# Performance work log

Hardware: AMD Instinct MI355X
Metric: run time of the kernel (lower is better)

The kernel has to match this reference:

```python
import math
import jax
import jax.numpy as jnp
from jax import lax

D_MODEL = 1024
BATCH = 4
SEQ = 4096
DEPTH = 4
DEC_BATCH = 128
DEC_SEQ = 4
PAST_LEN = 8192

BRANCH_WIDTH = D_MODEL
N_BRANCH = 4
SSD_D_INNER = BRANCH_WIDTH
SSD_HEAD_DIM = 64
SSD_HEADS = SSD_D_INNER // SSD_HEAD_DIM
SSD_GROUPS = 4
SSD_STATE = 64
SSD_CONV = 4
SSD_CHUNK = 128
SSD_CONV_DIM = SSD_D_INNER + 2 * SSD_GROUPS * SSD_STATE
SC_WIDTH = BRANCH_WIDTH
SC_CONV = 3
ATTN_HEAD_DIM = 64
ATTN_HEADS = BRANCH_WIDTH // ATTN_HEAD_DIM
ATTN_KV_HEADS = 4
ATTN_GROUP = ATTN_HEADS // ATTN_KV_HEADS
WINDOW = 128
GM_WIDTH = BRANCH_WIDTH
GM_GROUPS = 8
GM_CHUNK = 128
D_FF = 2816
FFN_CONV = 3
EPS = 1e-6

IN_SIZES = (SSD_D_INNER, SSD_CONV_DIM, SSD_HEADS, 3 * SC_WIDTH, ATTN_HEADS * ATTN_HEAD_DIM,
            ATTN_KV_HEADS * ATTN_HEAD_DIM, ATTN_KV_HEADS * ATTN_HEAD_DIM, 2 * GM_WIDTH, N_BRANCH * D_MODEL)
IN_OFFSETS = tuple(sum(IN_SIZES[:i + 1]) for i in range(len(IN_SIZES) - 1))
D_IN = sum(IN_SIZES)


def rmsnorm(x, g):
    xf = x.astype(jnp.float32)
    xf = xf * lax.rsqrt(jnp.mean(xf * xf, axis=-1, keepdims=True) + EPS)
    return (xf * g.astype(jnp.float32)).astype(x.dtype)


def layernorm(x, g, b):
    xf = x.astype(jnp.float32)
    xc = xf - jnp.mean(xf, axis=-1, keepdims=True)
    xf = xc * lax.rsqrt(jnp.mean(xc * xc, axis=-1, keepdims=True) + EPS)
    return (xf * g.astype(jnp.float32) + b.astype(jnp.float32)).astype(x.dtype)


def causal_dwconv(x, w, prev, b=None):
    K = w.shape[0]
    L = x.shape[1]
    xp = jnp.concatenate([prev.astype(x.dtype), x], axis=1)
    y = xp[:, 0:L] * w[0]
    for j in range(1, K):
        y = y + xp[:, j:j + L] * w[j]
    if b is not None:
        y = y + b
    return y, xp[:, L:]


def ssd_scan(xdt, dtA, Bm, Cm, s0):
    f32 = jnp.float32
    b, l, h, p = xdt.shape
    g, n = Bm.shape[2], Bm.shape[3]
    r = h // g
    T = min(SSD_CHUNK, l)
    c = l // T
    X = xdt.astype(f32).reshape(b, c, T, g, r, p)
    Bc = Bm.astype(f32).reshape(b, c, T, g, n)
    Cc = Cm.astype(f32).reshape(b, c, T, g, n)
    A_cs = jnp.cumsum(dtA.astype(f32).reshape(b, c, T, g, r), axis=2)
    diff = A_cs[:, :, :, None] - A_cs[:, :, None, :]
    causal = jnp.tril(jnp.ones((T, T), dtype=bool))[None, None, :, :, None, None]
    Lmat = jnp.exp(jnp.where(causal, diff, -jnp.inf))
    CB = jnp.einsum('bctgn,bcsgn->bctsg', Cc, Bc)
    y_diag = jnp.einsum('bctsgr,bcsgrp->bctgrp', CB[..., None] * Lmat, X)
    decay_s = jnp.exp(A_cs[:, :, -1:] - A_cs)
    states = jnp.einsum('bcsgn,bcsgr,bcsgrp->bcgrpn', Bc, decay_s, X)
    chunk_decay = jnp.exp(A_cs[:, :, -1])

    def step(S, inp):
        st, dec = inp
        return S * dec[..., None, None] + st, S

    S0 = s0.astype(f32).reshape(b, g, r, p, n)
    S_fin, S_in = lax.scan(step, S0, (jnp.moveaxis(states, 1, 0), jnp.moveaxis(chunk_decay, 1, 0)))
    S_in = jnp.moveaxis(S_in, 0, 1)
    y_off = jnp.einsum('bctgn,bcgrpn,bctgr->bctgrp', Cc, S_in, jnp.exp(A_cs))
    y = (y_diag + y_off).reshape(b, l, h, p)
    return y, S_fin.reshape(b, h, p, n)


def ssd_mixer(z, xbc, dtr, conv_prev, ssm_prev, conv_w, conv_b, dt_bias, a_log, d_skip, norm_g):
    f32 = jnp.float32
    b, l = xbc.shape[:2]
    xbc, conv_new = causal_dwconv(xbc, conv_w, conv_prev, conv_b)
    xbc = jax.nn.silu(xbc)
    xs, Bm, Cm = jnp.split(xbc, [SSD_D_INNER, SSD_D_INNER + SSD_GROUPS * SSD_STATE], axis=-1)
    xh = xs.reshape(b, l, SSD_HEADS, SSD_HEAD_DIM).astype(f32)
    Bm = Bm.reshape(b, l, SSD_GROUPS, SSD_STATE)
    Cm = Cm.reshape(b, l, SSD_GROUPS, SSD_STATE)
    dt = jax.nn.softplus(dtr.astype(f32) + dt_bias.astype(f32))
    A = -jnp.exp(a_log.astype(f32))
    y, s_new = ssd_scan(xh * dt[..., None], dt * A, Bm, Cm, ssm_prev)
    y = y + xh * d_skip.astype(f32)[:, None]
    y = y.reshape(b, l, SSD_D_INNER) * jax.nn.silu(z.astype(f32))
    yg = y.reshape(b, l, SSD_GROUPS, SSD_D_INNER // SSD_GROUPS)
    yg = yg * lax.rsqrt(jnp.mean(yg * yg, axis=-1, keepdims=True) + EPS)
    y = yg.reshape(b, l, SSD_D_INNER) * norm_g.astype(f32)
    return y.astype(z.dtype), conv_new, s_new.astype(ssm_prev.dtype)


def shortconv_mixer(bcx, conv_prev, conv_w):
    Bg, Cg, xs = jnp.split(bcx, 3, axis=-1)
    y, conv_new = causal_dwconv(Cg * xs, conv_w, conv_prev)
    return Bg * y, conv_new


def alibi_slopes():
    return 2.0 ** (-8.0 * jnp.arange(1, ATTN_HEADS + 1, dtype=jnp.float32) / ATTN_HEADS)


def attn_core(q, k, v, dist, valid, sinks):
    f32 = jnp.float32
    slopes = alibi_slopes().reshape(ATTN_KV_HEADS, ATTN_GROUP)[:, :, None, None]
    s = jnp.einsum('bnqhgd,bnkhd->bnhgqk', q.astype(f32), k.astype(f32)) * (ATTN_HEAD_DIM ** -0.5)
    s = s - slopes * dist[:, None, None]
    s = jnp.where(valid[:, None, None], s, -jnp.inf)
    sink = sinks.astype(f32).reshape(ATTN_KV_HEADS, ATTN_GROUP)[:, :, None, None]
    m = jnp.maximum(jnp.max(s, axis=-1, keepdims=True), sink)
    pr = jnp.exp(s - m)
    pr = pr / (jnp.sum(pr, axis=-1, keepdims=True) + jnp.exp(sink - m))
    return jnp.einsum('bnhgqk,bnkhd->bnqhgd', pr, v.astype(f32))


def swa_prompt(q, k, v, sinks):
    b, l = q.shape[:2]
    nb = l // WINDOW
    qb = q.reshape(b, nb, WINDOW, ATTN_KV_HEADS, ATTN_GROUP, ATTN_HEAD_DIM)
    kb = k.reshape(b, nb, WINDOW, ATTN_KV_HEADS, ATTN_HEAD_DIM)
    vb = v.reshape(b, nb, WINDOW, ATTN_KV_HEADS, ATTN_HEAD_DIM)
    pad = ((0, 0), (1, 0), (0, 0), (0, 0), (0, 0))
    kk = jnp.concatenate([jnp.pad(kb, pad)[:, :-1], kb], axis=2)
    vv = jnp.concatenate([jnp.pad(vb, pad)[:, :-1], vb], axis=2)
    qpos = jnp.arange(WINDOW)
    kpos = jnp.arange(2 * WINDOW) - WINDOW
    dist = qpos[:, None] - kpos[None, :]
    band = (dist >= 0) & (dist <= WINDOW)
    blk = jnp.arange(nb)
    valid = band[None] & ((blk[:, None, None] > 0) | (kpos[None, None, :] >= 0))
    o = attn_core(qb, kk, vv, dist[None].astype(jnp.float32), valid, sinks)
    nbuf = min(WINDOW, l)
    return o.reshape(b, l, ATTN_HEADS * ATTN_HEAD_DIM).astype(q.dtype), k[:, l - nbuf:], v[:, l - nbuf:]


def swa_sample(q, k, v, k_buf, v_buf, sinks):
    b, l = q.shape[:2]
    nbuf = k_buf.shape[1]
    kk = jnp.concatenate([k_buf.astype(k.dtype), k], axis=1)
    vv = jnp.concatenate([v_buf.astype(v.dtype), v], axis=1)
    dist = (nbuf + jnp.arange(l))[:, None] - jnp.arange(nbuf + l)[None, :]
    valid = (dist >= 0) & (dist <= WINDOW)
    o = attn_core(q[:, None], kk[:, None], vv[:, None], dist[None].astype(jnp.float32), valid[None], sinks)
    return o.reshape(b, l, ATTN_HEADS * ATTN_HEAD_DIM).astype(q.dtype), kk[:, l:], vv[:, l:]


def gmlp_mixer(uv, ln_g, ln_b, w_s, b_s):
    uv = jax.nn.gelu(uv)
    u, v = jnp.split(uv, 2, axis=-1)
    v = layernorm(v, ln_g, ln_b)
    b, l = v.shape[:2]
    T = min(GM_CHUNK, l)
    c = l // T
    vg = v.reshape(b, c, T, GM_GROUPS, GM_WIDTH // GM_GROUPS)
    W = jnp.tril(w_s[:, :T, :T])
    mixed = jnp.einsum('gts,bcsgf->bctgf', W, vg) + b_s[:, :T].T[None, None, :, :, None]
    return u * mixed.reshape(b, l, GM_WIDTH).astype(u.dtype), v


def conv_ffn(h, conv_prev, w_up, conv_w, conv_b, w_down):
    up, conv_new = causal_dwconv(h @ w_up, conv_w, conv_prev, conv_b)
    a, g = jnp.split(up, 2, axis=-1)
    return (jax.nn.silu(a) * g) @ w_down, conv_new


def run_group(x, c, is_prompt, ssm_st, ssd_conv_st, sc_conv_st, k_st, v_st, ffn_conv_st,
              w_ada, b_ada, g_norm_mix, w_in, ssd_conv_w, ssd_conv_b, ssd_dt_bias, ssd_a_log, ssd_d,
              ssd_norm_g, sc_conv_w, attn_sinks, gm_ln_g, gm_ln_b, gm_w_s, gm_b_s, w_branch, w_o,
              g_norm_ffn, ffn_w_up, ffn_conv_w, ffn_conv_b, ffn_w_down, g_final):
    b, l = x.shape[:2]
    dtp = x.dtype
    new = [[] for _ in range(6 if is_prompt else 7)]
    for i in range(DEPTH):
        mod = (jax.nn.silu(c) @ w_ada[i] + b_ada[i])[:, None, :]
        sh1, sc1, ga1, sh2, sc2, ga2 = jnp.split(mod, 6, axis=-1)
        h = rmsnorm(x, g_norm_mix[i]) * (1 + sc1) + sh1
        z, xbc, dtr, bcx, q, k, v, uv, gates = jnp.split(h @ w_in[i], IN_OFFSETS, axis=-1)
        if is_prompt:
            ssm0 = jnp.zeros((b, SSD_HEADS, SSD_HEAD_DIM, SSD_STATE), dtp)
            ssdc0 = jnp.zeros((b, SSD_CONV - 1, SSD_CONV_DIM), dtp)
            scc0 = jnp.zeros((b, SC_CONV - 1, SC_WIDTH), dtp)
            ffc0 = jnp.zeros((b, FFN_CONV - 1, 2 * D_FF), dtp)
        else:
            ssm0, ssdc0, scc0, ffc0 = ssm_st[i], ssd_conv_st[i], sc_conv_st[i], ffn_conv_st[i]
        ya, ssdc1, ssm1 = ssd_mixer(z, xbc, dtr, ssdc0, ssm0, ssd_conv_w[i], ssd_conv_b[i],
                                    ssd_dt_bias[i], ssd_a_log[i], ssd_d[i], ssd_norm_g[i])
        yb, scc1 = shortconv_mixer(bcx, scc0, sc_conv_w[i])
        q = q.reshape(b, l, ATTN_KV_HEADS, ATTN_GROUP, ATTN_HEAD_DIM)
        k = k.reshape(b, l, ATTN_KV_HEADS, ATTN_HEAD_DIM)
        v = v.reshape(b, l, ATTN_KV_HEADS, ATTN_HEAD_DIM)
        if is_prompt:
            yc, k1, v1 = swa_prompt(q, k, v, attn_sinks[i])
        else:
            yc, k1, v1 = swa_sample(q, k, v, k_st[i], v_st[i], attn_sinks[i])
# ... rest of the reference not shown
```

## Files before the change

### kernel.hip

```cpp
#include <hip/hip_runtime.h>
#include <hip/hip_cooperative_groups.h>
#include <cstdio>
namespace cg = cooperative_groups;

typedef unsigned short bf16_t;
typedef short bf16x8 __attribute__((ext_vector_type(8)));
typedef float f32x4 __attribute__((ext_vector_type(4)));
typedef unsigned u32x4 __attribute__((ext_vector_type(4)));
typedef unsigned u32x2 __attribute__((ext_vector_type(2)));
#define LAS __attribute__((address_space(3)))

constexpr int NTOK = 16896, NPR = 16384;
constexpr int LDP = 13568;
constexpr int C_Z = 0, C_XBC = 1024, C_DTR = 2560, C_BCX = 2576, C_Q = 5648, C_K = 6672, C_V = 6928, C_UV = 7184, C_GATE = 9232, C_END = 13328;
constexpr int NCOND = 132;
constexpr float EPSF = 1e-6f;

constexpr size_t WS_WIN = 0;
constexpr size_t WS_WBR = WS_WIN + (size_t)4 * 13568 * 1024 * 2;
constexpr size_t WS_WO = WS_WBR + (size_t)16 * 1024 * 1024 * 2;
constexpr size_t WS_WUP = WS_WO + (size_t)4 * 1024 * 1024 * 2;
constexpr size_t WS_WDN = WS_WUP + (size_t)4 * 5632 * 1024 * 2;
constexpr size_t WS_WADA = WS_WDN + (size_t)4 * 1024 * 2816 * 2;
constexpr size_t WS_CACT = WS_WADA + (size_t)4 * 6144 * 1024 * 2;
constexpr size_t WS_MOD = WS_CACT + (size_t)256 * 1024 * 2;
constexpr size_t WS_H = WS_MOD + (size_t)4 * NCOND * 6144 * 4;
constexpr size_t WS_MSUM = WS_H + (size_t)NTOK * 1024 * 2;
constexpr size_t WS_PROJ = WS_MSUM + (size_t)NTOK * 1024 * 4;
constexpr size_t WS_END = WS_PROJ + (size_t)NTOK * LDP * 2;
constexpr size_t WS_BAR = WS_END;
constexpr size_t WS_SSDST = WS_WADA;
constexpr size_t WS_SSDDEC = WS_WADA + (size_t)4 * 32 * 16 * 4096 * 4;
constexpr size_t UP_BYTES = (size_t)NTOK * 5632 * 2;

constexpr size_t O_YP = 0, O_YS = 16777216, O_PSSM = O_YS + 524288, O_PSSDC = O_PSSM + 1048576, O_PSCC = O_PSSDC + 73728,
                 O_PK = O_PSCC + 32768, O_PV = O_PK + 524288, O_PFFC = O_PV + 524288, O_SSSM = O_PFFC + 180224,
                 O_SSSDC = O_SSSM + 33554432, O_SSCC = O_SSSDC + 2359296, O_SK = O_SSCC + 1048576, O_SV = O_SK + 16777216,
                 O_SFFC = O_SV + 16777216, O_SGMV = O_SFFC + 5767168, O_END = O_SGMV + 2097152;

struct Params { const float* in[34]; float* out; unsigned char* ws; int ph_lo, ph_hi; };

constexpr int LDS_BYTES = 155648;

__device__ __forceinline__ float bf2f(bf16_t v) { return __uint_as_float((unsigned)v << 16); }
__device__ __forceinline__ float bflo(unsigned v) { return __uint_as_float(v << 16); }
__device__ __forceinline__ float bfhi(unsigned v) { return __uint_as_float(v & 0xffff0000u); }
__device__ __forceinline__ unsigned pk2(float lo, float hi) { unsigned r; asm("v_cvt_pk_bf16_f32 %0, %1, %2" : "=v"(r) : "v"(lo), "v"(hi)); return r; }
__device__ __forceinline__ bf16_t f2bf(float f) { return (bf16_t)(pk2(f, 0.f) & 0xffffu); }
__device__ __forceinline__ float shx(float v, int o, int lane) { return __int_as_float(__builtin_amdgcn_ds_bpermute((lane ^ o) << 2, __float_as_int(v))); }
__device__ __forceinline__ float wave_sum(float v, int lane) {
#pragma unroll
    for (int o = 32; o > 0; o >>= 1) v += shx(v, o, lane);
    return v;
}
__device__ __forceinline__ int otid() { int t = threadIdx.x; asm volatile("" : "+v"(t)); return t; }
__device__ __forceinline__ float sigmoidf_(float x) { return 1.f / (1.f + __expf(-x)); }
__device__ __forceinline__ float siluf_(float x) { return x / (1.f + __expf(-x)); }
__device__ __forceinline__ float geluf_(float x) { const float u = 0.7978845608f * (x + 0.044715f * x * x * x); return x / (1.f + __expf(-2.f * u)); }
__device__ __forceinline__ float softplusf_(float x) { return fmaxf(x, 0.f) + log1pf(__expf(-fabsf(x))); }
__device__ __forceinline__ float silu_fast(float x) { return x * __builtin_amdgcn_rcpf(1.f + __expf(-x)); }
__device__ __forceinline__ float sigmoid_fast(float x) { return __builtin_amdgcn_rcpf(1.f + __expf(-x)); }
__device__ __forceinline__ float gelu_fast(float x) { const float u = 0.7978845608f * (x + 0.044715f * x * x * x); return x * __builtin_amdgcn_rcpf(1.f + __expf(-2.f * u)); }
__device__ __forceinline__ int cond_row(int r) { return r < NPR ? (r >> 12) : 4 + ((r - NPR) >> 2); }
__device__ __forceinline__ int seq_start(int r) { return r < NPR ? (r & ~4095) : NPR + ((r - NPR) & ~3); }

constexpr int BM = 256, BK = 64, HALF = 128, HTB = HALF * BK * 2;
__device__ __forceinline__ int lds_byte(int r, int c) { const int st = (r >> 4) * 2 + (c >> 5), rr = r & 15, cc = c & 31, ob = rr * 64 + cc * 2; return st * 1024 + (ob ^ (((ob >> 9) & 1) << 5)); }
__device__ __forceinline__ void stage_rc(int b, int& R, int& C) { const int st = b / 1024, sb = b % 1024, swz = sb ^ (((sb >> 9) & 1) << 5); R = (st >> 1) * 16 + swz / 64; C = (st & 1) * 32 + (swz % 64) / 2; }
__device__ __forceinline__ int perm32(int rho) { const int n = rho >> 4, i = rho & 15; return 8 * (i >> 2) + 4 * n + (i & 3); }

struct Unit { int pm, pn, z; };
struct Gemm { const bf16_t* A; const bf16_t* Bt; int lda, ldb, K, nM, nN; int ao0, ao1, ao2, ao3; size_t zB; };
__device__ __forceinline__ int gemm_aofs(const Gemm& g, int z) { return z == 0 ? g.ao0 : (z == 1 ? g.ao1 : (z == 2 ? g.ao2 : g.ao3)); }

template <int ZN> __device__ __forceinline__ bool unit_next(const Gemm& g, int i, Unit& u) {
    const int tile = i / ZN; u.z = i - tile * ZN;
    const long L = (long)tile * gridDim.x + blockIdx.x; const int nwg = g.nM * g.nN; if (L >= nwg) return false;
    int wgid = (int)L; { const int q = nwg / 8, r = nwg % 8, xcd = wgid % 8, off = wgid / 8; wgid = (xcd < r ? xcd * (q + 1) : r * (q + 1) + (xcd - r) * q) + off; }
    const int nig = 8 * g.nN, gid = wgid / nig, fm = gid * 8, gsz = (g.nM - fm) < 8 ? (g.nM - fm) : 8;
    u.pm = fm + ((wgid % nig) % gsz); u.pn = (wgid % nig) / gsz; return true;
}

template <class Epi, int ZN>
__device__ __forceinline__ void gemm_phase(LAS unsigned char* lds, const Gemm g, const Epi& E) {
    const int tid = otid(), wid = __builtin_amdgcn_readfirstlane(tid >> 6), lane = tid & 63, wr = wid >> 2, wc = wid & 3, fr = lane & 15, fq = lane >> 4;
    const int K = g.K, nt = K / BK;
    unsigned voffA[2], voffB[2];
#pragma unroll
    for (int i = 0; i < 2; ++i) { int R, C; stage_rc(tid * 16 + i * 8192, R, C); const int Rb = Epi::PERM ? ((R & ~31) + perm32(R & 31)) : R;
        voffA[i] = (unsigned)(R * g.lda + C) * 2u; voffB[i] = (unsigned)(Rb * g.ldb + C) * 2u; }
    const size_t kstep = (size_t)(BK * 2);
    const size_t hstepA = (size_t)HALF * g.lda * 2, hstepB = (size_t)HALF * g.ldb * 2;
    const size_t tstepA = 2 * hstepA, tstepB = 2 * hstepB;
    const unsigned ldsw = (unsigned)wid * 1024u;
    const int aoff = lds_byte(wr * 64 + fr, fq * 8), boff = lds_byte(wc * 32 + fr, fq * 8);
#define PG8_SA(b, h) (((b) * 2 + (h)) * HTB)
#define PG8_SB(b, h) ((4 + (b) * 2 + (h)) * HTB)
#define PG8_STAGE(bufoff, gbase, voff) do { _Pragma("unroll") for (int _i = 0; _i < 2; ++_i) \
        __builtin_amdgcn_global_load_lds((const unsigned*)((const char*)(gbase) + (voff)[_i]), (LAS unsigned*)(lds + (bufoff) + ldsw + _i * 8192), 16, 0, 0); } while (0)
#define PG8_LDA(dst, b, h) do { _Pragma("unroll") for (int m = 0; m < 4; ++m) _Pragma("unroll") for (int k = 0; k < 2; ++k) dst[m][k] = *(const LAS bf16x8*)(lds + PG8_SA(b, h) + aoff + m * 2048 + k * 1024); } while (0)
#define PG8_LDB(dst, b, h) do { _Pragma("unroll") for (int n = 0; n < 2; ++n) _Pragma("unroll") for (int k = 0; k < 2; ++k) dst[n][k] = *(const LAS bf16x8*)(lds + PG8_SB(b, h) + boff + n * 2048 + k * 1024); } while (0)
#define PG8_MMA(ai, bj, At, Bt) do { __builtin_amdgcn_s_setprio(1); _Pragma("unroll") for (int m = 0; m < 4; ++m) _Pragma("unroll") for (int n = 0; n < 2; ++n) _Pragma("unroll") for (int k = 0; k < 2; ++k) \
        acc[ai][bj][m][n] = __builtin_amdgcn_mfma_f32_16x16x32_bf16(Bt[n][k], At[m][k], acc[ai][bj][m][n], 0, 0, 0); __builtin_amdgcn_s_setprio(0); } while (0)
#define PG8_WAIT_V(n) asm volatile("s_waitcnt vmcnt(" #n ")" ::: "memory")
#define PG8_WAIT_L(n) asm volatile("s_waitcnt lgkmcnt(" #n ")" ::: "memory")
#define PG8_BAR __builtin_amdgcn_s_barrier()
#define PG8_SCHED __builtin_amdgcn_sched_barrier(0)
    Unit cur, nxt; int ui = 0;
    if (!unit_next<ZN>(g, 0, cur)) return;
    f32x4 acc[2][2][4][2];
#pragma unroll
    for (int a = 0; a < 2; ++a)
#pragma unroll
        for (int b = 0; b < 2; ++b)
#pragma unroll
            for (int m = 0; m < 4; ++m)
#pragma unroll
                for (int n = 0; n < 2; ++n) acc[a][b][m][n] = (f32x4){0.f, 0.f, 0.f, 0.f};
    bf16x8 At[4][2], B0[2][2], B1[2][2];
    const char* cA = (const char*)g.A + (size_t)cur.pm * tstepA + (size_t)gemm_aofs(g, cur.z) * 2;
    const char* cB = (const char*)g.Bt + (size_t)cur.pn * tstepB + (size_t)cur.z * g.zB * 2;
    PG8_WAIT_V(0);
    PG8_STAGE(PG8_SB(0, 0), cB, voffB); PG8_STAGE(PG8_SA(0, 0), cA, voffA); PG8_STAGE(PG8_SB(0, 1), cB + hstepB, voffB); PG8_STAGE(PG8_SA(0, 1), cA + hstepA, voffA);
    if (wr == 1) PG8_BAR;
    PG8_WAIT_V(4); PG8_BAR;
    PG8_STAGE(PG8_SB(1, 0), cB + kstep, voffB); PG8_STAGE(PG8_SA(1, 0), cA + kstep, voffA); PG8_STAGE(PG8_SB(1, 1), cB + hstepB + kstep, voffB);
    PG8_WAIT_V(6); PG8_BAR;
    for (;;) {
        const bool has_next = unit_next<ZN>(g, ui + 1, nxt);
        const char* nA = has_next ? (const char*)g.A + (size_t)nxt.pm * tstepA + (size_t)gemm_aofs(g, nxt.z) * 2 : cA;
        const char* nB = has_next ? (const char*)g.Bt + (size_t)nxt.pn * tstepB + (size_t)nxt.z * g.zB * 2 : cB;
        for (int t = 0; t < nt; t += 2) {
            const bool last = (t == nt - 2);
            const char* a1 = cA + (size_t)(t + 1) * kstep;
            const char* a2 = last ? nA : cA + (size_t)(t + 2) * kstep; const char* b2 = last ? nB : cB + (size_t)(t + 2) * kstep;
            const char* a3 = a2 + kstep; const char* b3 = b2 + kstep;
            PG8_LDB(B0, 0, 0); PG8_SCHED; PG8_LDA(At, 0, 0); PG8_STAGE(PG8_SA(1, 1), a1 + hstepA, voffA);
            PG8_WAIT_L(8); PG8_BAR; PG8_WAIT_L(0); PG8_MMA(0, 0, At, B0); PG8_BAR; PG8_SCHED;
            PG8_LDB(B1, 0, 1); PG8_STAGE(PG8_SB(0, 0), b2, voffB);
            PG8_BAR; PG8_WAIT_L(0); PG8_MMA(0, 1, At, B1); PG8_BAR;
// ... 18 lines not shown
            for (int b = 0; b < 2; ++b)
#pragma unroll
                for (int m = 0; m < 4; ++m)
#pragma unroll
                    for (int n = 0; n < 2; ++n) acc[a][b][m][n] = (f32x4){0.f, 0.f, 0.f, 0.f};
        cur = nxt; cA = nA; cB = nB; ++ui;
    }
    PG8_WAIT_V(0);
    if (wr == 0) PG8_BAR;
    PG8_BAR;
#undef PG8_SA
#undef PG8_SB
#undef PG8_STAGE
#undef PG8_LDA
#undef PG8_LDB
#undef PG8_MMA
#undef PG8_WAIT_V
#undef PG8_WAIT_L
#undef PG8_BAR
#undef PG8_SCHED
}

struct EpiMod {
    static constexpr bool PERM = false;
    float* mod; const float* bada;
    __device__ __forceinline__ void operator()(const f32x4 (&acc)[2][2][4][2], const Unit& u, int wr, int wc, int fr, int fq) const {
        f32x4 bv[2][2];
#pragma unroll
        for (int bj = 0; bj < 2; ++bj)
#pragma unroll
            for (int n = 0; n < 2; ++n) bv[bj][n] = *(const f32x4*)(bada + u.pn * BM + bj * HALF + wc * 32 + n * 16 + fq * 4);
#pragma unroll
        for (int ai = 0; ai < 2; ++ai)
#pragma unroll
            for (int m = 0; m < 4; ++m) { const int r = u.pm * BM + ai * HALF + wr * 64 + m * 16 + fr; if (r >= NCOND) continue;
#pragma unroll
                for (int bj = 0; bj < 2; ++bj)
#pragma unroll
                    for (int n = 0; n < 2; ++n) { const int c = u.pn * BM + bj * HALF + wc * 32 + n * 16 + fq * 4; const int layer = c / 6144, cc = c - layer * 6144;
                        *(f32x4*)(mod + ((size_t)(layer * NCOND + r)) * 6144 + cc) = acc[ai][bj][m][n] + bv[bj][n]; } }
    }
};
struct EpiProj {
    static constexpr bool PERM = true;
    bf16_t* O;
    __device__ __forceinline__ void operator()(const f32x4 (&acc)[2][2][4][2], const Unit& u, int wr, int wc, int fr, int fq) const {
#pragma unroll
        for (int bj = 0; bj < 2; ++bj) { const int c = u.pn * BM + bj * HALF + wc * 32 + fq * 8; const int mode = (c >= C_GATE) ? 2 : (c >= C_UV ? 1 : 0);
#pragma unroll
            for (int ai = 0; ai < 2; ++ai)
#pragma unroll
                for (int m = 0; m < 4; ++m) { const int r = u.pm * BM + ai * HALF + wr * 64 + m * 16 + fr;
                    float v[8];
#pragma unroll
                    for (int i = 0; i < 8; ++i) { float x = acc[ai][bj][m][i >> 2][i & 3]; v[i] = mode == 2 ? sigmoid_fast(x) : (mode == 1 ? gelu_fast(x) : x); }
                    u32x4 o; o[0] = pk2(v[0], v[1]); o[1] = pk2(v[2], v[3]); o[2] = pk2(v[4], v[5]); o[3] = pk2(v[6], v[7]);
                    *(u32x4*)(O + (size_t)r * LDP + c) = o; } }
    }
};
struct EpiUp {
    static constexpr bool PERM = true;
    bf16_t* O;
    __device__ __forceinline__ void operator()(const f32x4 (&acc)[2][2][4][2], const Unit& u, int wr, int wc, int fr, int fq) const {
#pragma unroll
        for (int bj = 0; bj < 2; ++bj) { const int c = u.pn * BM + bj * HALF + wc * 32 + fq * 8;
#pragma unroll
            for (int ai = 0; ai < 2; ++ai)
#pragma unroll
                for (int m = 0; m < 4; ++m) { const int r = u.pm * BM + ai * HALF + wr * 64 + m * 16 + fr;
                    const f32x4 a = acc[ai][bj][m][0], b = acc[ai][bj][m][1];
                    u32x4 o; o[0] = pk2(a[0], a[1]); o[1] = pk2(a[2], a[3]); o[2] = pk2(b[0], b[1]); o[3] = pk2(b[2], b[3]);
                    *(u32x4*)(O + (size_t)r * 5632 + c) = o; } }
    }
};
struct EpiBranch {
    static constexpr bool PERM = true;
    const bf16_t* proj; float* msum; bf16_t* merged;
    __device__ __forceinline__ void operator()(const f32x4 (&acc)[2][2][4][2], const Unit& u, int wr, int wc, int fr, int fq) const {
        const int z = u.z;
#pragma unroll
        for (int bj = 0; bj < 2; ++bj) { const int c = u.pn * BM + bj * HALF + wc * 32 + fq * 8;
#pragma unroll
            for (int ai = 0; ai < 2; ++ai) {
                u32x4 gt[4]; f32x4 s0[4], s1[4];
#pragma unroll
                for (int m = 0; m < 4; ++m) { const int r = u.pm * BM + ai * HALF + wr * 64 + m * 16 + fr;
                    gt[m] = *(const u32x4*)(proj + (size_t)r * LDP + C_GATE + z * 1024 + c);
                    s0[m] = (f32x4){0.f, 0.f, 0.f, 0.f}; s1[m] = s0[m];
                    if (z > 0) { const float* mp = msum + (size_t)r * 1024 + c; s0[m] = *(const f32x4*)mp; s1[m] = *(const f32x4*)(mp + 4); } }
#pragma unroll
                for (int m = 0; m < 4; ++m) { const int r = u.pm * BM + ai * HALF + wr * 64 + m * 16 + fr; float* mp = msum + (size_t)r * 1024 + c;
                    const f32x4 a = acc[ai][bj][m][0], b = acc[ai][bj][m][1]; const u32x4 gv = gt[m]; f32x4 t0 = s0[m], t1 = s1[m];
                    t0[0] += bflo(gv[0]) * a[0]; t0[1] += bfhi(gv[0]) * a[1]; t0[2] += bflo(gv[1]) * a[2]; t0[3] += bfhi(gv[1]) * a[3];
                    t1[0] += bflo(gv[2]) * b[0]; t1[1] += bfhi(gv[2]) * b[1]; t1[2] += bflo(gv[3]) * b[2]; t1[3] += bfhi(gv[3]) * b[3];
                    if (z < 3) { *(f32x4*)mp = t0; *(f32x4*)(mp + 4) = t1; }
                    else { u32x4 o; o[0] = pk2(t0[0], t0[1]); o[1] = pk2(t0[2], t0[3]); o[2] = pk2(t1[0], t1[1]); o[3] = pk2(t1[2], t1[3]);
                        *(u32x4*)(merged + (size_t)r * 1024 + c) = o; } } } }
    }
};
struct EpiResid {
    static constexpr bool PERM = false;
    const float* xin_p; const float* xin_s; float* xout; const float* ga;
    __device__ __forceinline__ void operator()(const f32x4 (&acc)[2][2][4][2], const Unit& u, int wr, int wc, int fr, int fq) const {
        const float* gr = ga + (size_t)(u.pm >> 4) * 6144;
        f32x4 gv[2][2];
#pragma unroll
        for (int bj = 0; bj < 2; ++bj)
#pragma unroll
            for (int n = 0; n < 2; ++n) gv[bj][n] = *(const f32x4*)(gr + u.pn * BM + bj * HALF + wc * 32 + n * 16 + fq * 4);
#pragma unroll
        for (int am = 0; am < 4; ++am) { const int ai = am >> 1, m0 = (am & 1) * 2;
            f32x4 xv[2][2][2];
#pragma unroll
            for (int mm = 0; mm < 2; ++mm) { const int r = u.pm * BM + ai * HALF + wr * 64 + (m0 + mm) * 16 + fr;
#pragma unroll
                for (int bj = 0; bj < 2; ++bj)
#pragma unroll
                    for (int n = 0; n < 2; ++n) xv[mm][bj][n] = *(const f32x4*)(xin_p + (size_t)r * 1024 + u.pn * BM + bj * HALF + wc * 32 + n * 16 + fq * 4); }
#pragma unroll
            for (int mm = 0; mm < 2; ++mm) { const int r = u.pm * BM + ai * HALF + wr * 64 + (m0 + mm) * 16 + fr;
#pragma unroll
                for (int bj = 0; bj < 2; ++bj)
#pragma unroll
                    for (int n = 0; n < 2; ++n) *(f32x4*)(xout + (size_t)r * 1024 + u.pn * BM + bj * HALF + wc * 32 + n * 16 + fq * 4) = xv[mm][bj][n] + gv[bj][n] * acc[ai][bj][m0 + mm][n]; } }
    }
};

struct CTile { const float* src; bf16_t* dst; int K, N, k0, n0; };
__device__ __forceinline__ CTile conv_decode(const Params& P, int t) {
    constexpr int T_IN = 3392, T_BR = 1024, T_O = 256, T_UP = 1408, T_DN = 704, T_ADA = 1536, T_L = T_IN + T_BR + T_O + T_UP + T_DN + T_ADA;
    const int layer = t / T_L; int r = t - layer * T_L; CTile c;
    if (r < T_IN) { c.src = P.in[13] + (size_t)layer * 1024 * 13328; c.dst = (bf16_t*)(P.ws + WS_WIN) + (size_t)layer * 13568 * 1024; c.K = 1024; c.N = 13328; c.k0 = (r / 212) * 64; c.n0 = (r % 212) * 64; return c; }
    r -= T_IN;
    if (r < T_BR) { const int br = r >> 8, q = r & 255; c.src = P.in[26] + (size_t)(layer * 4 + br) * 1048576; c.dst = (bf16_t*)(P.ws + WS_WBR) + (size_t)(layer * 4 + br) * 1048576; c.K = 1024; c.N = 1024; c.k0 = (q >> 4) * 64; c.n0 = (q & 15) * 64; return c; }
    r -= T_BR;
    if (r < T_O) { c.src = P.in[27] + (size_t)layer * 1048576; c.dst = (bf16_t*)(P.ws + WS_WO) + (size_t)layer * 1048576; c.K = 1024; c.N = 1024; c.k0 = (r >> 4) * 64; c.n0 = (r & 15) * 64; return c; }
    r -= T_O;
    if (r < T_UP) { c.src = P.in[29] + (size_t)layer * 1024 * 5632; c.dst = (bf16_t*)(P.ws + WS_WUP) + (size_t)layer * 5632 * 1024; c.K = 1024; c.N = 5632; c.k0 = (r / 88) * 64; c.n0 = (r % 88) * 64; return c; }
    r -= T_UP;
    if (r < T_DN) { c.src = P.in[32] + (size_t)layer * 2816 * 1024; c.dst = (bf16_t*)(P.ws + WS_WDN) + (size_t)layer * 1024 * 2816; c.K = 2816; c.N = 1024; c.k0 = (r >> 4) * 64; c.n0 = (r & 15) * 64; return c; }
    r -= T_DN;
    c.src = P.in[10] + (size_t)layer * 1024 * 6144; c.dst = (bf16_t*)(P.ws + WS_WADA) + (size_t)layer * 6144 * 1024; c.K = 1024; c.N = 6144; c.k0 = (r / 96) * 64; c.n0 = (r % 96) * 64; return c;
}
__device__ __forceinline__ void phase_convert(const Params& P, float* T) {
    constexpr int NT = 4 * 8320;
    const int tid = otid();
    int t = blockIdx.x;
    CTile cur = conv_decode(P, t < NT ? t : 0);
    float v[8], nv[8];
#pragma unroll
    for (int e = 0; e < 8; ++e) { const int idx = tid + e * 512, k = idx >> 6, n = idx & 63; v[e] = (t < NT && cur.n0 + n < cur.N) ? cur.src[(size_t)(cur.k0 + k) * cur.N + cur.n0 + n] : 0.f; }
    for (; t < NT; t += gridDim.x) {
        const int tn = t + gridDim.x; const bool hn = tn < NT; const CTile nxt = conv_decode(P, hn ? tn : 0);
#pragma unroll
        for (int e = 0; e < 8; ++e) { const int idx = tid + e * 512, k = idx >> 6, n = idx & 63; nv[e] = (hn && nxt.n0 + n < nxt.N) ? nxt.src[(size_t)(nxt.k0 + k) * nxt.N + nxt.n0 + n] : 0.f; }
#pragma unroll
        for (int e = 0; e < 8; ++e) { const int idx = tid + e * 512, k = idx >> 6, n = idx & 63; T[k * 65 + n] = v[e]; }
        __syncthreads();
        { const int n = tid >> 3, kc = (tid & 7) * 8; float x[8];
#pragma unroll
          for (int j = 0; j < 8; ++j) x[j] = T[(kc + j) * 65 + n];
          u32x4 o; o[0] = pk2(x[0], x[1]); o[1] = pk2(x[2], x[3]); o[2] = pk2(x[4], x[5]); o[3] = pk2(x[6], x[7]);
          *(u32x4*)(cur.dst + (size_t)(cur.n0 + n) * cur.K + cur.k0 + kc) = o; }
        __syncthreads();
#pragma unroll
        for (int e = 0; e < 8; ++e) v[e] = nv[e];
        cur = nxt;
    }
    bf16_t* cact = (bf16_t*)(P.ws + WS_CACT);
    for (int i = blockIdx.x * 512 + otid(); i < 256 * 1024; i += gridDim.x * 512) {
        const int r = i >> 10, c = i & 1023; float v = 0.f;
        if (r < 4) v = siluf_(P.in[2][r * 1024 + c]); else if (r < NCOND) v = siluf_(P.in[3][(r - 4) * 1024 + c]);
        cact[i] = f2bf(v);
    }
}

__device__ __forceinline__ void phase_norm(const float* xp, const float* xs, const float* g, const float* modL, int shofs, int scofs, bf16_t* hout) {
    const int tid = otid(); const int w = tid >> 6, lane = tid & 63;
    for (int r = blockIdx.x * 8 + w; r < NTOK; r += gridDim.x * 8) {
        const float* x = r < NPR ? xp + (size_t)r * 1024 : xs + (size_t)(r - NPR) * 1024;
// ... 532 lines not shown
    float wa[3][8], wg[3][8], ba[8], bgv[8], pa[2][8], pg[2][8];
#pragma unroll
    for (int k = 0; k < 3; ++k) { const f32x4 a0 = *(const f32x4*)(cw + k * 5632 + j0), a1 = *(const f32x4*)(cw + k * 5632 + j0 + 4), g0 = *(const f32x4*)(cw + k * 5632 + 2816 + j0), g1 = *(const f32x4*)(cw + k * 5632 + 2816 + j0 + 4);
#pragma unroll
        for (int i = 0; i < 4; ++i) { wa[k][i] = a0[i]; wa[k][4 + i] = a1[i]; wg[k][i] = g0[i]; wg[k][4 + i] = g1[i]; } }
    { const f32x4 a0 = *(const f32x4*)(cb + j0), a1 = *(const f32x4*)(cb + j0 + 4), g0 = *(const f32x4*)(cb + 2816 + j0), g1 = *(const f32x4*)(cb + 2816 + j0 + 4);
#pragma unroll
      for (int i = 0; i < 4; ++i) { ba[i] = a0[i]; ba[4 + i] = a1[i]; bgv[i] = g0[i]; bgv[4 + i] = g1[i]; } }
    const int ss = seq_start(r0); const bool havePrev = (r0 - 2 >= ss);
#pragma unroll
    for (int k = 0; k < 2; ++k) {
        if (havePrev) { const u32x4 ua = *(const u32x4*)(up + (size_t)(r0 - 2 + k) * 5632 + j0), ug = *(const u32x4*)(up + (size_t)(r0 - 2 + k) * 5632 + 2816 + j0);
#pragma unroll
            for (int i = 0; i < 4; ++i) { pa[k][2 * i] = bflo(ua[i]); pa[k][2 * i + 1] = bfhi(ua[i]); pg[k][2 * i] = bflo(ug[i]); pg[k][2 * i + 1] = bfhi(ug[i]); } }
        else if (r0 >= NPR) { const float* pp = P.in[9] + ((size_t)(layer * 128 + ((r0 - NPR) >> 2)) * 2 + k) * 5632;
#pragma unroll
            for (int i = 0; i < 8; ++i) { pa[k][i] = pp[j0 + i]; pg[k][i] = pp[2816 + j0 + i]; } }
        else {
#pragma unroll
            for (int i = 0; i < 8; ++i) { pa[k][i] = 0.f; pg[k][i] = 0.f; } } }
#pragma unroll
    for (int kb = 0; kb < R; kb += 4) { u32x4 ua[4], ug[4];
#pragma unroll
        for (int q = 0; q < 4; ++q) { ua[q] = *(const u32x4*)(up + (size_t)(r0 + kb + q) * 5632 + j0); ug[q] = *(const u32x4*)(up + (size_t)(r0 + kb + q) * 5632 + 2816 + j0); }
#pragma unroll
        for (int q = 0; q < 4; ++q) { const int r = r0 + kb + q; float ca[8], cgv[8], o[8];
#pragma unroll
            for (int i = 0; i < 4; ++i) { ca[2 * i] = bflo(ua[q][i]); ca[2 * i + 1] = bfhi(ua[q][i]); cgv[2 * i] = bflo(ug[q][i]); cgv[2 * i + 1] = bfhi(ug[q][i]); }
#pragma unroll
            for (int i = 0; i < 8; ++i) { const float a = ba[i] + wa[0][i] * pa[0][i] + wa[1][i] * pa[1][i] + wa[2][i] * ca[i], g = bgv[i] + wg[0][i] * pg[0][i] + wg[1][i] * pg[1][i] + wg[2][i] * cgv[i];
                o[i] = silu_fast(a) * g; pa[0][i] = pa[1][i]; pa[1][i] = ca[i]; pg[0][i] = pg[1][i]; pg[1][i] = cgv[i]; }
            u32x4 ov; ov[0] = pk2(o[0], o[1]); ov[1] = pk2(o[2], o[3]); ov[2] = pk2(o[4], o[5]); ov[3] = pk2(o[6], o[7]);
            *(u32x4*)(act + (size_t)r * 2816 + j0) = ov;
            float* so = nullptr;
            if (r < NPR) { const int l = r & 4095; if (l >= 4094) so = P.out + O_PFFC + ((size_t)((layer * 4 + (r >> 12)) * 2 + (l - 4094))) * 5632; }
            else { const int l = (r - NPR) & 3; if (l >= 2) so = P.out + O_SFFC + ((size_t)((layer * 128 + ((r - NPR) >> 2)) * 2 + (l - 2))) * 5632; }
            if (so) {
#pragma unroll
                for (int i = 0; i < 8; ++i) { so[j0 + i] = ca[i]; so[2816 + j0 + i] = cgv[i]; } }
        } }
}
__device__ __forceinline__ void phase_ffn_act(const Params& P, int layer) {
    constexpr int NU_P = 2048 * 352, NU_S = 128 * 352;
    for (int u = blockIdx.x * 512 + otid(); u < NU_P + NU_S; u += gridDim.x * 512) {
        if (u < NU_P) { const int rb = u / 352, oc = u - rb * 352; ffn_act_unit<8>(P, layer, rb * 8, oc); }
        else { const int v = u - NU_P, sq = v / 352, oc = v - sq * 352; ffn_act_unit<4>(P, layer, NPR + sq * 4, oc); }
    }
}

__device__ __forceinline__ void sgemm_partial(const bf16_t* A, int lda, const bf16_t* Bt, int ldb, int K, int row0, int col0, float* red, int tid) {
    const int w = tid >> 6, lane = tid & 63, fr = lane & 15, fq = lane >> 4;
    const int kw = K >> 3, k0 = w * kw;
    f32x4 acc[2][4];
#pragma unroll
    for (int mt = 0; mt < 2; ++mt)
#pragma unroll
        for (int nt = 0; nt < 4; ++nt) acc[mt][nt] = (f32x4){0.f, 0.f, 0.f, 0.f};
    const bf16_t* ap = A + (size_t)(row0 + fr) * lda + k0 + fq * 8;
    const bf16_t* bp = Bt + (size_t)(col0 + fr) * ldb + k0 + fq * 8;
    const int nks = kw >> 5;
#pragma unroll 4
    for (int ks = 0; ks < nks; ++ks) { bf16x8 a[2], b[4];
#pragma unroll
        for (int mt = 0; mt < 2; ++mt) a[mt] = *(const bf16x8*)(ap + (size_t)mt * 16 * lda + ks * 32);
#pragma unroll
        for (int nt = 0; nt < 4; ++nt) b[nt] = *(const bf16x8*)(bp + (size_t)nt * 16 * ldb + ks * 32);
#pragma unroll
        for (int mt = 0; mt < 2; ++mt)
#pragma unroll
            for (int nt = 0; nt < 4; ++nt) acc[mt][nt] = __builtin_amdgcn_mfma_f32_16x16x32_bf16(a[mt], b[nt], acc[mt][nt], 0, 0, 0); }
#pragma unroll
    for (int mt = 0; mt < 2; ++mt)
#pragma unroll
        for (int nt = 0; nt < 4; ++nt)
#pragma unroll
            for (int j = 0; j < 4; ++j) red[(w * 32 + mt * 16 + fq * 4 + j) * 64 + nt * 16 + fr] = acc[mt][nt][j];
}
__device__ __forceinline__ f32x4 sgemm_reduce(const float* red, int tid) {
    const int row = tid >> 4, c4 = (tid & 15) * 4; f32x4 sacc = (f32x4){0.f, 0.f, 0.f, 0.f};
#pragma unroll
    for (int w = 0; w < 8; ++w) sacc += *(const f32x4*)(red + (w * 32 + row) * 64 + c4);
    return sacc;
}
__device__ __forceinline__ void sample_branch(const Params& P, int layer, float* red) {
    const int tid = otid(); const bf16_t* proj = (const bf16_t*)(P.ws + WS_PROJ); bf16_t* hbuf = (bf16_t*)(P.ws + WS_H);
    for (int piece = blockIdx.x; piece < 256; piece += gridDim.x) {
        const int row0 = (piece >> 4) * 32, col0 = (piece & 15) * 64; const size_t r = NPR + row0 + (tid >> 4); const int c = col0 + (tid & 15) * 4;
        f32x4 sum = (f32x4){0.f, 0.f, 0.f, 0.f};
        for (int z = 0; z < 4; ++z) {
            const int ao = z == 0 ? C_Z : (z == 1 ? C_BCX : (z == 2 ? C_Q : C_UV));
            __syncthreads();
            sgemm_partial(proj + (size_t)NPR * LDP + ao, LDP, (const bf16_t*)(P.ws + WS_WBR) + (size_t)(layer * 4 + z) * 1048576, 1024, 1024, row0, col0, red, tid);
            __syncthreads();
            const f32x4 v = sgemm_reduce(red, tid);
            const u32x2 gv = *(const u32x2*)(proj + r * LDP + C_GATE + z * 1024 + c);
            sum[0] += bflo(gv[0]) * v[0]; sum[1] += bfhi(gv[0]) * v[1]; sum[2] += bflo(gv[1]) * v[2]; sum[3] += bfhi(gv[1]) * v[3];
        }
        u32x2 o; o[0] = pk2(sum[0], sum[1]); o[1] = pk2(sum[2], sum[3]); *(u32x2*)(hbuf + r * 1024 + c) = o;
    }
}
__device__ __forceinline__ void sample_resid(const Params& P, const bf16_t* A, int lda, const bf16_t* Bt, int K, const float* xin_s, float* xout, const float* ga, float* red) {
    const int tid = otid();
    for (int piece = blockIdx.x; piece < 256; piece += gridDim.x) {
        const int row0 = (piece >> 4) * 32, col0 = (piece & 15) * 64; const int rs = row0 + (tid >> 4), c = col0 + (tid & 15) * 4;
        __syncthreads();
        sgemm_partial(A, lda, Bt, K, K, row0, col0, red, tid);
        __syncthreads();
        const f32x4 v = sgemm_reduce(red, tid);
        const f32x4 xv = *(const f32x4*)(xin_s + (size_t)rs * 1024 + c), gv = *(const f32x4*)(ga + (size_t)(4 + (rs >> 2)) * 6144 + c);
        *(f32x4*)(xout + (size_t)(NPR + rs) * 1024 + c) = xv + gv * v;
    }
}

__device__ __forceinline__ void grid_bar(unsigned* ctr, unsigned& epoch) {
    asm volatile("s_waitcnt vmcnt(0) lgkmcnt(0)" ::: "memory");
    __syncthreads();
    epoch += 1;
    if (otid() == 0) {
        __builtin_amdgcn_fence(__ATOMIC_RELEASE, "agent");
        asm volatile("s_waitcnt vmcnt(0) lgkmcnt(0)" ::: "memory");
        __hip_atomic_fetch_add(ctr, 1u, __ATOMIC_RELAXED, __HIP_MEMORY_SCOPE_AGENT);
        const unsigned target = epoch * gridDim.x;
        while (__hip_atomic_load(ctr, __ATOMIC_RELAXED, __HIP_MEMORY_SCOPE_AGENT) < target) __builtin_amdgcn_s_sleep(1);
        __builtin_amdgcn_fence(__ATOMIC_ACQUIRE, "agent");
        asm volatile("s_waitcnt vmcnt(0) lgkmcnt(0)" ::: "memory");
    }
    __syncthreads();
}

#ifndef PHMASK
#define PHMASK 0xFFFFFFFF
#endif
#define EN(x) ((PHMASK >> (x)) & 1)
#ifndef DRYM
#define DRYM 0
#endif
#ifndef DBL
#define DBL 0
#endif
#define REP(x) (((DBL >> (x)) & 1) ? 2 : 1)
constexpr int PH_PER_LAYER = 11, N_PHASES = 2 + 4 * PH_PER_LAYER + 1;

__global__ void __launch_bounds__(512, 2) mega_fwd(Params PK) {
    extern __shared__ __attribute__((aligned(16))) unsigned char lds_raw[];
    cg::grid_group grid = cg::this_grid();
    LAS unsigned char* ldsl = (LAS unsigned char*)lds_raw;
    unsigned epoch = 0;
    for (int ph = PK.ph_lo; ph < PK.ph_hi; ++ph) {
        Params P = PK;
        { unsigned char* w_ = P.ws; asm volatile("" : "+s"(w_)); P.ws = w_; float* o_ = P.out; asm volatile("" : "+s"(o_)); P.out = o_; }
        unsigned* barctr = (unsigned*)(P.ws + WS_BAR);
        bf16_t* proj = (bf16_t*)(P.ws + WS_PROJ);
        bf16_t* hbuf = (bf16_t*)(P.ws + WS_H);
        float* xbuf = P.out;
        float* mod = (float*)(P.ws + WS_MOD);
        if (ph == 0) { for (int rp = 0; rp < REP(0); ++rp) phase_convert(P, (float*)lds_raw); }
        else if (ph == 1) {
            Gemm g{(const bf16_t*)(P.ws + WS_CACT), (const bf16_t*)(P.ws + WS_WADA), 1024, 1024, 1024, 1, 96, 0, 0, 0, 0, 0};
            EpiMod E{mod, P.in[11]};
            for (int rp = 0; rp < REP(1); ++rp) gemm_phase<EpiMod, 1>(ldsl, g, E);
        }
        else if (ph == N_PHASES - 1) { phase_final_norm(xbuf, P.in[33]); }
        else {
            const int layer = (ph - 2) / PH_PER_LAYER, sp = (ph - 2) % PH_PER_LAYER;
            const float* modL = mod + (size_t)layer * NCOND * 6144;
            const float* xin_p = layer == 0 ? P.in[0] : xbuf; const float* xin_s = layer == 0 ? P.in[1] : xbuf + (size_t)NPR * 1024;
            if (sp == 0) { for (int rp = 0; rp < REP(16); ++rp) phase_norm(xin_p, xin_s, P.in[12] + layer * 1024, modL, 0, 1024, hbuf); }
            else if (sp == 1) {
                Gemm g{hbuf, (const bf16_t*)(P.ws + WS_WIN) + (size_t)layer * 13568 * 1024, 1024, 1024, 1024, 66, 53, 0, 0, 0, 0, 0};
                EpiProj E{proj};
                for (int rp = 0; rp < REP(2); ++rp) gemm_phase<EpiProj, 1>(ldsl, g, E);
            }
            else if (sp == 2) {
                for (int it = blockIdx.x; it < 3972 + 256; it += gridDim.x) {
                    if (it < 512) { for (int rp = 0; rp < REP(3); ++rp) ssd_pass1_item(P, layer, it, lds_raw); }
                    else if (it < 1024) { for (int rp = (DRYM & 1) ? 0 : 1; rp < 2; ++rp) attn_prompt_item(P, layer, it - 512, lds_raw, rp == 0 && P.ph_lo == 0); }
                    else if (it < 1536) { for (int rp = (DRYM & 2) ? 0 : 1; rp < 2; ++rp) attn_sample_item(P, layer, it - 1024, (float*)lds_raw, rp == 0 && P.ph_lo == 0); }
                    else if (it < 2560) { for (int rp = (DRYM & 4) ? 0 : 1; rp < 2; ++rp) gmlp_prompt_item(P, layer, it - 1536, lds_raw, rp == 0 && P.ph_lo == 0); }
                    else if (it < 2688) { if (EN(8)) gmlp_sample_item(P, layer, it - 2560, (float*)lds_raw); }
                    else if (it < 3840) { for (int rp = (DRYM & 8) ? 0 : 1; rp < 2; ++rp) shortconv_item(P, layer, it - 2688, rp == 0 && P.ph_lo == 0); }
                    else if (it < 3972) ssdconv_state_item(P, layer, it - 3840);
// ... 55 lines not shown
```

Baseline: 7.714 ms.

## Accumulate branch sum in bf16, prefetch sample-branch operands, use fast reciprocals

The prompt branch epilogue now keeps its running gated sum in the bf16 merged buffer instead of an fp32 scratch array, which halves the read-modify-write traffic across the four branch GEMMs. The cost is rounding to bf16 after each partial sum. The sample-branch small GEMM now loads the next branch's A/B fragments into registers before reducing the current one, so global loads overlap with the LDS reduction. sigmoid and silu switch to hardware reciprocal approximations, which cost a little accuracy.

```diff
diff --git a/kernel.hip b/kernel.hip
--- a/kernel.hip
+++ b/kernel.hip
@@ -54,8 +54,8 @@
     return v;
 }
 __device__ __forceinline__ int otid() { int t = threadIdx.x; asm volatile("" : "+v"(t)); return t; }
-__device__ __forceinline__ float sigmoidf_(float x) { return 1.f / (1.f + __expf(-x)); }
-__device__ __forceinline__ float siluf_(float x) { return x / (1.f + __expf(-x)); }
+__device__ __forceinline__ float sigmoidf_(float x) { return __builtin_amdgcn_rcpf(1.f + __expf(-x)); }
+__device__ __forceinline__ float siluf_(float x) { return x * __builtin_amdgcn_rcpf(1.f + __expf(-x)); }
 __device__ __forceinline__ float geluf_(float x) { const float u = 0.7978845608f * (x + 0.044715f * x * x * x); return x / (1.f + __expf(-2.f * u)); }
 __device__ __forceinline__ float softplusf_(float x) { return fmaxf(x, 0.f) + log1pf(__expf(-fabsf(x))); }
 __device__ __forceinline__ float silu_fast(float x) { return x * __builtin_amdgcn_rcpf(1.f + __expf(-x)); }
@@ -240,20 +240,19 @@
         for (int bj = 0; bj < 2; ++bj) { const int c = u.pn * BM + bj * HALF + wc * 32 + fq * 8;
 #pragma unroll
             for (int ai = 0; ai < 2; ++ai) {
-                u32x4 gt[4]; f32x4 s0[4], s1[4];
+                u32x4 gt[4], pv[4];
 #pragma unroll
                 for (int m = 0; m < 4; ++m) { const int r = u.pm * BM + ai * HALF + wr * 64 + m * 16 + fr;
                     gt[m] = *(const u32x4*)(proj + (size_t)r * LDP + C_GATE + z * 1024 + c);
-                    s0[m] = (f32x4){0.f, 0.f, 0.f, 0.f}; s1[m] = s0[m];
-                    if (z > 0) { const float* mp = msum + (size_t)r * 1024 + c; s0[m] = *(const f32x4*)mp; s1[m] = *(const f32x4*)(mp + 4); } }
-#pragma unroll
-                for (int m = 0; m < 4; ++m) { const int r = u.pm * BM + ai * HALF + wr * 64 + m * 16 + fr; float* mp = msum + (size_t)r * 1024 + c;
-                    const f32x4 a = acc[ai][bj][m][0], b = acc[ai][bj][m][1]; const u32x4 gv = gt[m]; f32x4 t0 = s0[m], t1 = s1[m];
-                    t0[0] += bflo(gv[0]) * a[0]; t0[1] += bfhi(gv[0]) * a[1]; t0[2] += bflo(gv[1]) * a[2]; t0[3] += bfhi(gv[1]) * a[3];
-                    t1[0] += bflo(gv[2]) * b[0]; t1[1] += bfhi(gv[2]) * b[1]; t1[2] += bflo(gv[3]) * b[2]; t1[3] += bfhi(gv[3]) * b[3];
-                    if (z < 3) { *(f32x4*)mp = t0; *(f32x4*)(mp + 4) = t1; }
-                    else { u32x4 o; o[0] = pk2(t0[0], t0[1]); o[1] = pk2(t0[2], t0[3]); o[2] = pk2(t1[0], t1[1]); o[3] = pk2(t1[2], t1[3]);
-                        *(u32x4*)(merged + (size_t)r * 1024 + c) = o; } } } }
+                    pv[m] = (u32x4){0u, 0u, 0u, 0u};
+                    if (z > 0) pv[m] = *(const u32x4*)(merged + (size_t)r * 1024 + c); }
+#pragma unroll
+                for (int m = 0; m < 4; ++m) { const int r = u.pm * BM + ai * HALF + wr * 64 + m * 16 + fr;
+                    const f32x4 a = acc[ai][bj][m][0], b = acc[ai][bj][m][1]; const u32x4 gv = gt[m], p = pv[m];
+                    u32x4 o;
+                    o[0] = pk2(bflo(p[0]) + bflo(gv[0]) * a[0], bfhi(p[0]) + bfhi(gv[0]) * a[1]); o[1] = pk2(bflo(p[1]) + bflo(gv[1]) * a[2], bfhi(p[1]) + bfhi(gv[1]) * a[3]);
+                    o[2] = pk2(bflo(p[2]) + bflo(gv[2]) * b[0], bfhi(p[2]) + bfhi(gv[2]) * b[1]); o[3] = pk2(bflo(p[3]) + bflo(gv[3]) * b[2], bfhi(p[3]) + bfhi(gv[3]) * b[3]);
+                    *(u32x4*)(merged + (size_t)r * 1024 + c) = o; } } }
     }
 };
 struct EpiResid {
@@ -952,21 +951,51 @@
     for (int w = 0; w < 8; ++w) sacc += *(const f32x4*)(red + (w * 32 + row) * 64 + c4);
     return sacc;
 }
+__device__ __forceinline__ void sg_load4(const bf16_t* ap, int lda, const bf16_t* bp, int ldb, bf16x8 (&a)[4][2], bf16x8 (&b)[4][4]) {
+#pragma unroll
+    for (int ks = 0; ks < 4; ++ks) {
+#pragma unroll
+        for (int mt = 0; mt < 2; ++mt) a[ks][mt] = *(const bf16x8*)(ap + (size_t)mt * 16 * lda + ks * 32);
+#pragma unroll
+        for (int nt = 0; nt < 4; ++nt) b[ks][nt] = *(const bf16x8*)(bp + (size_t)nt * 16 * ldb + ks * 32); }
+}
 __device__ __forceinline__ void sample_branch(const Params& P, int layer, float* red) {
-    const int tid = otid(); const bf16_t* proj = (const bf16_t*)(P.ws + WS_PROJ); bf16_t* hbuf = (bf16_t*)(P.ws + WS_H);
+    const int tid = otid(), w = tid >> 6, lane = tid & 63, fr = lane & 15, fq = lane >> 4;
+    const bf16_t* proj = (const bf16_t*)(P.ws + WS_PROJ); bf16_t* hbuf = (bf16_t*)(P.ws + WS_H);
     for (int piece = blockIdx.x; piece < 256; piece += gridDim.x) {
         const int row0 = (piece >> 4) * 32, col0 = (piece & 15) * 64; const size_t r = NPR + row0 + (tid >> 4); const int c = col0 + (tid & 15) * 4;
+        const bf16_t* abase = proj + (size_t)(NPR + row0 + fr) * LDP + w * 128 + fq * 8;
+        const bf16_t* bbase = (const bf16_t*)(P.ws + WS_WBR) + (size_t)layer * 4 * 1048576 + (size_t)(col0 + fr) * 1024 + w * 128 + fq * 8;
+        bf16x8 a[4][2], b[4][4];
+        sg_load4(abase + C_Z, LDP, bbase, 1024, a, b);
         f32x4 sum = (f32x4){0.f, 0.f, 0.f, 0.f};
         for (int z = 0; z < 4; ++z) {
-            const int ao = z == 0 ? C_Z : (z == 1 ? C_BCX : (z == 2 ? C_Q : C_UV));
+            f32x4 acc[2][4];
+#pragma unroll
+            for (int mt = 0; mt < 2; ++mt)
+#pragma unroll
+                for (int nt = 0; nt < 4; ++nt) acc[mt][nt] = (f32x4){0.f, 0.f, 0.f, 0.f};
+#pragma unroll
+            for (int ks = 0; ks < 4; ++ks)
+#pragma unroll
+                for (int mt = 0; mt < 2; ++mt)
+#pragma unroll
+                    for (int nt = 0; nt < 4; ++nt) acc[mt][nt] = __builtin_amdgcn_mfma_f32_16x16x32_bf16(a[ks][mt], b[ks][nt], acc[mt][nt], 0, 0, 0);
+            if (z < 3) { const int ao = z == 0 ? C_BCX : (z == 1 ? C_Q : C_UV); sg_load4(abase + ao, LDP, bbase + (size_t)(z + 1) * 1048576, 1024, a, b); }
+            const u32x2 gv = *(const u32x2*)(proj + r * LDP + C_GATE + z * 1024 + c);
             __syncthreads();
-            sgemm_partial(proj + (size_t)NPR * LDP + ao, LDP, (const bf16_t*)(P.ws + WS_WBR) + (size_t)(layer * 4 + z) * 1048576, 1024, 1024, row0, col0, red, tid);
+#pragma unroll
+            for (int mt = 0; mt < 2; ++mt)
+#pragma unroll
+                for (int nt = 0; nt < 4; ++nt)
+#pragma unroll
+                    for (int j = 0; j < 4; ++j) red[(w * 32 + mt * 16 + fq * 4 + j) * 64 + nt * 16 + fr] = acc[mt][nt][j];
             __syncthreads();
             const f32x4 v = sgemm_reduce(red, tid);
-            const u32x2 gv = *(const u32x2*)(proj + r * LDP + C_GATE + z * 1024 + c);
             sum[0] += bflo(gv[0]) * v[0]; sum[1] += bfhi(gv[0]) * v[1]; sum[2] += bflo(gv[1]) * v[2]; sum[3] += bfhi(gv[1]) * v[3];
         }
         u32x2 o; o[0] = pk2(sum[0], sum[1]); o[1] = pk2(sum[2], sum[3]); *(u32x2*)(hbuf + r * 1024 + c) = o;
+        __syncthreads();
     }
 }
 __device__ __forceinline__ void sample_resid(const Params& P, const bf16_t* A, int lda, const bf16_t* Bt, int K, const float* xin_s, float* xout, const float* ga, float* red) {
```

New measurement: 7.657 ms. No clear change (-0.7%).
